# Performance work log

Measured on AMD Instinct MI355X. Metric: run time of the kernel, lower is better.

Reference implementation:

```python
"""Interleaved hybrid decoder trunk: two consecutive pre-RMSNorm residual layers.

Layer i uses token mixer (i mod 2): 0 = S5-style grouped complex-diagonal state-space layer,
1 = FoX forgetting attention. Every layer is followed by a gated ConvFFN channel mixer.
Every sub-layer is modulated by the per-sequence conditioning vector c via adaLN shift/scale/gate.

Inputs:  x (BATCH, SEQ, D_MODEL) float32, c (BATCH, D_MODEL) float32, plus stacked parameters.
Output:  (BATCH, SEQ, D_MODEL).
"""
import jax, jax.numpy as jnp
from jax import lax
import numpy as np

D_MODEL = 1024
BATCH = 2
SEQ = 8192
DEPTH = 2

N_MIXERS = 2
S5_GROUP = 16
S5_GROUPS = D_MODEL // S5_GROUP
S5_STATE = 64
S5_CHUNK = 128
DT_MIN = 1e-3
DT_MAX = 1e-1
FOX_HEADS = 16
FOX_HEAD_DIM = D_MODEL // FOX_HEADS
Q_BLOCK = 128
FGATE_B_LO = 2.0
FGATE_B_HI = 6.0
D_FF = 2816
CONV_W = 3
EPS = 1e-6
N_S5 = (DEPTH + 1) // 2
N_FOX = DEPTH // 2


def rmsnorm(x, g):
    x32 = x.astype(jnp.float32)
    y = x32 * lax.rsqrt(jnp.mean(x32 * x32, axis=-1, keepdims=True) + EPS)
    return (y * g.astype(jnp.float32)).astype(x.dtype)


def adaln_params(c, w, b):
    mod = jax.nn.silu(c) @ w + b
    shift, scale, gate = jnp.split(mod, 3, axis=-1)
    return shift[:, None, :], scale[:, None, :], gate[:, None, :]


def modulate(x, g, shift, scale):
    return rmsnorm(x, g) * (1.0 + scale) + shift


def s5_mixer(h, w_in, lam_re, lam_im, log_dt, b_re, b_im, c_re, c_im, d_skip, w_glu, w_out):
    """h (B,S,D). Groups of 16 channels drive a 64-dim complex diagonal state (MIMO)."""
    f32 = jnp.float32
    Bsz, S, _ = h.shape
    u = h @ w_in
    ug = u.reshape(Bsz, S, S5_GROUPS, S5_GROUP)
    lre = lam_re.astype(f32)
    lim = lam_im.astype(f32)
    dt = jnp.exp(log_dt.astype(f32))[:, None]
    mag = jnp.exp(lre * dt)
    lb_re = mag * jnp.cos(lim * dt)
    lb_im = mag * jnp.sin(lim * dt)
    num_re = lb_re - 1.0
    den = lre * lre + lim * lim
    k_re = (num_re * lre + lb_im * lim) / den
    k_im = (lb_im * lre - num_re * lim) / den
    br = b_re.astype(f32)
    bi = b_im.astype(f32)
    bb_re = k_re[..., None] * br - k_im[..., None] * bi
    bb_im = k_re[..., None] * bi + k_im[..., None] * br
    cr = c_re.astype(f32)
    ci = c_im.astype(f32)

    def combine(left, right):
        a1r, a1i, b1r, b1i = left
        a2r, a2i, b2r, b2i = right
        ar = a2r * a1r - a2i * a1i
        ai = a2r * a1i + a2i * a1r
        b_r = a2r * b1r - a2i * b1i + b2r
        b_i = a2r * b1i + a2i * b1r + b2i
        return ar, ai, b_r, b_i

    def chunk_step(carry, u_c):
        h_re, h_im = carry
        bu_re = jnp.einsum('blgc,gpc->blgp', u_c, bb_re)
        bu_im = jnp.einsum('blgc,gpc->blgp', u_c, bb_im)
        bu_re = bu_re.at[:, 0].add(lb_re * h_re - lb_im * h_im)
        bu_im = bu_im.at[:, 0].add(lb_re * h_im + lb_im * h_re)
        a_re = jnp.broadcast_to(lb_re, bu_re.shape)
        a_im = jnp.broadcast_to(lb_im, bu_im.shape)
        _, _, hs_re, hs_im = lax.associative_scan(combine, (a_re, a_im, bu_re, bu_im), axis=1)
        y = jnp.einsum('blgp,gcp->blgc', hs_re, cr) - jnp.einsum('blgp,gcp->blgc', hs_im, ci)
        return (hs_re[:, -1], hs_im[:, -1]), y

    n_chunks = S // S5_CHUNK
    u_chunks = ug.reshape(Bsz, n_chunks, S5_CHUNK, S5_GROUPS, S5_GROUP).transpose(1, 0, 2, 3, 4)
    h0 = (jnp.zeros((Bsz, S5_GROUPS, S5_STATE), f32), jnp.zeros((Bsz, S5_GROUPS, S5_STATE), f32))
    _, ys = lax.scan(chunk_step, h0, u_chunks)
    y = ys.transpose(1, 0, 2, 3, 4).reshape(Bsz, S, D_MODEL)
    y = y + d_skip.astype(f32) * u.astype(f32)
    y = jax.nn.gelu(y)
    y = y * jax.nn.sigmoid(y @ w_glu.astype(f32))
    return (y @ w_out.astype(f32)).astype(h.dtype)


def fox_mixer(h, w_in, b_f, w_out):
    """Forgetting attention: logit[t,s] = q_t.k_s/sqrt(d) + sum_{s<j<=t} log f_j, causal."""
    f32 = jnp.float32
    Bsz, S, _ = h.shape
    proj = h @ w_in
    q = proj[..., :D_MODEL].reshape(Bsz, S, FOX_HEADS, FOX_HEAD_DIM) * (FOX_HEAD_DIM ** -0.5)
    k = proj[..., D_MODEL:2 * D_MODEL].reshape(Bsz, S, FOX_HEADS, FOX_HEAD_DIM)
    v = proj[..., 2 * D_MODEL:3 * D_MODEL].reshape(Bsz, S, FOX_HEADS, FOX_HEAD_DIM)
    f_logit = proj[..., 3 * D_MODEL:]
    log_f = jax.nn.log_sigmoid((f_logit + b_f).astype(f32))
    F = lax.cumsum(log_f, axis=1).transpose(0, 2, 1)
    n_q = S // Q_BLOCK
    q_blocks = q.reshape(Bsz, n_q, Q_BLOCK, FOX_HEADS, FOX_HEAD_DIM).transpose(1, 0, 3, 2, 4)
    F_blocks = F.reshape(Bsz, FOX_HEADS, n_q, Q_BLOCK).transpose(2, 0, 1, 3)
    k_pos = jnp.arange(S)

    def attend_block(args):
        qi, q_blk, Fq = args
        s = jnp.einsum('bhqd,bshd->bhqs', q_blk, k).astype(f32)
        s = s + Fq[..., None] - F[:, :, None, :]
        q_pos = qi * Q_BLOCK + jnp.arange(Q_BLOCK)
        causal = k_pos[None, :] <= q_pos[:, None]
        s = jnp.where(causal, s, -jnp.inf)
        p = jax.nn.softmax(s, axis=-1)
        return jnp.einsum('bhqs,bshd->bqhd', p.astype(v.dtype), v)

    o = lax.map(attend_block, (jnp.arange(n_q), q_blocks, F_blocks))
    o = o.transpose(1, 0, 2, 3, 4).reshape(Bsz, S, D_MODEL)
    return o @ w_out


def conv_ffn(h, w_up, conv_w, conv_b, w_down):
    """Gated MLP with causal depthwise conv (width 3) on the activated branch."""
    up = h @ w_up
    a, b = jnp.split(up, 2, axis=-1)
    S = a.shape[1]
    ap = jnp.pad(a, ((0, 0), (CONV_W - 1, 0), (0, 0)))
    a_conv = conv_b
    for i in range(CONV_W):
        a_conv = a_conv + ap[:, i:i + S] * conv_w[i]
    return (jax.nn.silu(a_conv) * b) @ w_down


def setup_inputs(seed: int = 0) -> dict:
    key = jax.random.key(seed)
    ks = jax.random.split(key, 32)
    f32 = jnp.float32
    D, G, P, Cg, H, F = D_MODEL, S5_GROUPS, S5_STATE, S5_GROUP, FOX_HEADS, D_FF
    nrm = lambda k, shape, s: jax.random.normal(k, shape, f32) * s
    x = nrm(ks[0], (BATCH, SEQ, D), 1.0)
    c = nrm(ks[1], (BATCH, D), 1.0)
    norm_g = 1.0 + nrm(ks[2], (DEPTH, 2, D), 0.01)
    ada_w = nrm(ks[3], (DEPTH, 2, D, 3 * D), 0.5 * D ** -0.5)
    ada_b = nrm(ks[4], (DEPTH, 2, 3 * D), 0.01)
    s5_w_in = nrm(ks[5], (N_S5, D, D), D ** -0.5)
    s5_lam_re = -0.5 + nrm(ks[6], (N_S5, G, P), 0.01)
    s5_lam_im = jnp.pi * jnp.arange(P, dtype=f32) + nrm(ks[7], (N_S5, G, P), 0.01)
    s5_log_dt = jax.random.uniform(ks[8], (N_S5, G), f32, np.log(DT_MIN), np.log(DT_MAX))
    s5_b_re = nrm(ks[9], (N_S5, G, P, Cg), (2.0 * Cg) ** -0.5)
    s5_b_im = nrm(ks[10], (N_S5, G, P, Cg), (2.0 * Cg) ** -0.5)
    s5_c_re = nrm(ks[11], (N_S5, G, Cg, P), (2.0 * P) ** -0.5)
    s5_c_im = nrm(ks[12], (N_S5, G, Cg, P), (2.0 * P) ** -0.5)
    s5_d = nrm(ks[13], (N_S5, D), 1.0)
    s5_w_glu = nrm(ks[14], (N_S5, D, D), D ** -0.5)
    s5_w_out = nrm(ks[15], (N_S5, D, D), D ** -0.5)
    fox_w_in = nrm(ks[16], (N_FOX, D, 3 * D + H), D ** -0.5)
    fox_b_f = jax.random.uniform(ks[17], (N_FOX, H), f32, FGATE_B_LO, FGATE_B_HI)
    fox_w_out = nrm(ks[18], (N_FOX, D, D), D ** -0.5)
    ffn_w_up = nrm(ks[19], (DEPTH, D, 2 * F), D ** -0.5)
    ffn_conv_w = nrm(ks[20], (DEPTH, CONV_W, F), CONV_W ** -0.5)
    ffn_conv_b = nrm(ks[21], (DEPTH, F), 0.01)
    ffn_w_down = nrm(ks[22], (DEPTH, F, D), F ** -0.5)
    final_g = 1.0 + nrm(ks[23], (D,), 0.01)
    return {"x": x, "c": c, "norm_g": norm_g, "ada_w": ada_w, "ada_b": ada_b,
            "s5_w_in": s5_w_in, "s5_lam_re": s5_lam_re, "s5_lam_im": s5_lam_im,
            "s5_log_dt": s5_log_dt, "s5_b_re": s5_b_re, "s5_b_im": s5_b_im,
            "s5_c_re": s5_c_re, "s5_c_im": s5_c_im, "s5_d": s5_d,
            "s5_w_glu": s5_w_glu, "s5_w_out": s5_w_out,
            "fox_w_in": fox_w_in, "fox_b_f": fox_b_f, "fox_w_out": fox_w_out,
            "ffn_w_up": ffn_w_up, "ffn_conv_w": ffn_conv_w, "ffn_conv_b": ffn_conv_b,
            "ffn_w_down": ffn_w_down, "final_g": final_g}


def reference(x, c, norm_g, ada_w, ada_b,
              s5_w_in, s5_lam_re, s5_lam_im, s5_log_dt, s5_b_re, s5_b_im,
              s5_c_re, s5_c_im, s5_d, s5_w_glu, s5_w_out,
              fox_w_in, fox_b_f, fox_w_out,
              ffn_w_up, ffn_conv_w, ffn_conv_b, ffn_w_down, final_g):
    h = x
    for i in range(DEPTH):
        j = i // N_MIXERS
        shift, scale, gate = adaln_params(c, ada_w[i, 0], ada_b[i, 0])
        hn = modulate(h, norm_g[i, 0], shift, scale)
        if i % N_MIXERS == 0:
            m = s5_mixer(hn, s5_w_in[j], s5_lam_re[j], s5_lam_im[j], s5_log_dt[j],
                         s5_b_re[j], s5_b_im[j], s5_c_re[j], s5_c_im[j], s5_d[j],
                         s5_w_glu[j], s5_w_out[j])
        else:
            m = fox_mixer(hn, fox_w_in[j], fox_b_f[j], fox_w_out[j])
        h = (h + gate * m).astype(x.dtype)
        shift, scale, gate = adaln_params(c, ada_w[i, 1], ada_b[i, 1])
        hn = modulate(h, norm_g[i, 1], shift, scale)
        f = conv_ffn(hn, ffn_w_up[i], ffn_conv_w[i], ffn_conv_b[i], ffn_w_down[i])
        h = (h + gate * f).astype(x.dtype)
    return rmsnorm(h, final_g)
```

## Files before the change

kernel.hip:

```cpp
#include <hip/hip_runtime.h>
#include <hip/hip_cooperative_groups.h>
#include <cstdio>
#include <cstdint>
__device__ __forceinline__ int opaque_tid() { int t; asm volatile("v_mov_b32 %0, %1" : "=v"(t) : "v"((int)threadIdx.x)); return t; }
namespace pg8 {
#define PG8_LAS __attribute__((address_space(3)))
typedef unsigned short bf16_t;
typedef short bf16x8 __attribute__((ext_vector_type(8)));
typedef float f32x4 __attribute__((ext_vector_type(4)));
typedef unsigned u32x4 __attribute__((ext_vector_type(4)));
constexpr int BM = 256, BK = 64, HALF = 128, HTB = HALF * BK * 2  , STAGE_BYTES = 8 * HTB, NXCD = 8, WGM = 8;

__host__ __device__ __forceinline__ int lds_byte(int r, int c) { const int st = (r >> 4) * 2 + (c >> 5), rr = r & 15, cc = c & 31, ob = rr * 64 + cc * 2; return st * 1024 + (ob ^ (((ob >> 9) & 1) << 5)); }
__host__ __device__ __forceinline__ void stage_rc(int b, int& R, int& C) { const int st = b / 1024, sb = b % 1024, swz = sb ^ (((sb >> 9) & 1) << 5); R = (st >> 1) * 16 + swz / 64; C = (st & 1) * 32 + (swz % 64) / 2; }
__host__ __device__ __forceinline__ int perm32(int rho) { const int n = rho >> 4, i = rho & 15; return 8 * (i >> 2) + 4 * n + (i & 3); }

struct Unit { int pm, pn; };
struct Gemm { const bf16_t* A; const bf16_t* Bt; int M, N, K, lda; };

struct StaticOrder {
    int nM, nN, nwg, G, c;
    __host__ __device__ void init(int M, int N, int G_, int c_) { nM = M / BM; nN = N / BM; nwg = nM * nN; G = G_; c = c_; }
    __host__ __device__ bool next(int i, Unit& u) const {
        const long L = (long)i * G + c; if (L >= nwg) return false;
// ... 462 lines not shown
  #define DMA_V(t,slot) glds16(vsrc+(long)(t)*KVBLK*DM,(unsigned)__builtin_amdgcn_readfirstlane(vdst+(slot)))
  const int vb0=(int)(lds0+LDS_V)+((lane>>4)&1)*32+(lane&3)*8+(4*hi+((lane&15)>>2))*64;
  const char*Kbase=shm+LDS_K; bf16x8 kf[8];
  const lds_cptr shm3=(lds_cptr)shm; const lds_cptr kp0=shm3+LDS_K+hi*1024+r32*16; const lds_cptr vp0=shm3+LDS_V+((lane>>4)&1)*32+(lane&3)*8+(4*hi+((lane&15)>>2))*64;
  const int NT=(q0+QB)/KVBLK;
  typedef __attribute__((address_space(3))) f32x4v* lds_f4p;
  if(do_bias){ const int nkeys=SEQ; const int e0=tid*16; const bool act=e0<nkeys;
    f32x4v v0={0.f,0.f,0.f,0.f},v1=v0,v2=v0,v3=v0;
    if(act){ const f32x4v*src=reinterpret_cast<const f32x4v*>(NLF+(size_t)(b*NHEAD+h)*SEQ+e0); v0=src[0];v1=src[1];v2=src[2];v3=src[3]; }
    v0[1]+=v0[0];v0[2]+=v0[1];v0[3]+=v0[2]; v1[0]+=v0[3];v1[1]+=v1[0];v1[2]+=v1[1];v1[3]+=v1[2]; v2[0]+=v1[3];v2[1]+=v2[0];v2[2]+=v2[1];v2[3]+=v2[2]; v3[0]+=v2[3];v3[1]+=v3[0];v3[2]+=v3[1];v3[3]+=v3[2];
    const float tot=v3[3]; float x=tot;
    #pragma unroll
    for(int o=1;o<64;o<<=1){ const float y=__shfl_up(x,o); if(lane>=o)x+=y; }
    if(lane==63)wsf[0]=x;
    asm volatile("s_waitcnt vmcnt(0) lgkmcnt(0)\n\ts_barrier":::"memory");
    float offs=x-tot;
    #pragma unroll
    for(int w=0;w<NW;++w){ const float wt=((const float*)(shm+LDS_WS))[w*64]; if(w<wid)offs+=wt; }
    if(act){ lds_f4p dst=(lds_f4p)(shm+LDS_FB)+tid*4; dst[0]=v0+offs;dst[1]=v1+offs;dst[2]=v2+offs;dst[3]=v3+offs; }
    asm volatile("s_waitcnt vmcnt(0) lgkmcnt(0)\n\ts_barrier":::"memory");
  }
  const lds_f4p fbq=(lds_f4p)(shm+LDS_FB)+hi;
  #define LDBIAS(C0,C1,t) do{ const lds_f4p fp_=fbq+16*(t); const f32x4v a0_=fp_[0],a1_=fp_[2],a2_=fp_[4],a3_=fp_[6],b0_=fp_[8],b1_=fp_[10],b2_=fp_[12],b3_=fp_[14]; \
    _Pragma("unroll") for(int r_=0;r_<4;++r_){ C0[r_]=a0_[r_]-mhat;C0[4+r_]=a1_[r_]-mhat;C0[8+r_]=a2_[r_]-mhat;C0[12+r_]=a3_[r_]-mhat; C1[r_]=b0_[r_]-mhat;C1[4+r_]=b1_[r_]-mhat;C1[8+r_]=b2_[r_]-mhat;C1[12+r_]=b3_[r_]-mhat; } }while(0)
  #define LDB_LOAD(C0,C1,t) do{ const lds_f4p fp_=fbq+16*(t); const f32x4v a0_=fp_[0],a1_=fp_[2],a2_=fp_[4],a3_=fp_[6],b0_=fp_[8],b1_=fp_[10],b2_=fp_[12],b3_=fp_[14]; \
    _Pragma("unroll") for(int r_=0;r_<4;++r_){ C0[r_]=a0_[r_];C0[4+r_]=a1_[r_];C0[8+r_]=a2_[r_];C0[12+r_]=a3_[r_]; C1[r_]=b0_[r_];C1[4+r_]=b1_[r_];C1[8+r_]=b2_[r_];C1[12+r_]=b3_[r_]; } }while(0)
  #define LDB_SUB(C0,C1) do{ _Pragma("unroll") for(int r_=0;r_<16;++r_){ C0[r_]-=mhat; C1[r_]-=mhat; } }while(0)
  DMA_K(0,0);DMA_V(0,0);DMA_K(1,SLOTB);
  bf16x8 qr[4];
  #pragma unroll
  for(int d0=0;d0<4;++d0)qr[d0]=*reinterpret_cast<const bf16x8*>(&Qw[(long)r32*DM+d0*16+hi*8]);
  float mhat=0.f,l_reg=0.f;f32x16 o[2];o[0]=f32x16{};o[1]=f32x16{};
  const int qrel=wid*QBLK+r32;
  #define CMASK(P0,P1,t) do{int jb_=(t)-(NT-4); if(jb_>=0)cmask(P0,P1,jb_,qrel,hi);}while(0)
  bool resc=false;
  #define START(P0,P1) do{ const float rm=rowmax(P0,P1); resc=false; \
    { const float dl=rm; mhat=fadd_s(mhat,dl); \
      _Pragma("unroll") for(int r=0;r<16;++r){P0[r]=fsub_s(P0[r],dl);P1[r]=fsub_s(P1[r],dl);} \
      } \
    _Pragma("unroll") for(int r=0;r<16;++r)P0[r]=__builtin_amdgcn_exp2f(P0[r]); }while(0)
  #define RESC() do{ if(resc){ asm volatile("s_waitcnt lgkmcnt(0)":::"memory"); \
      _Pragma("unroll") for(int d_=0;d_<2;++d_) _Pragma("unroll") for(int r=0;r<16;++r)o[d_][r]*=wsf[crow(r,hi)]; } }while(0)
  f32x16 pA0,pA1,pB0,pB1;
  int sl_prev=0,sl_cur=0,sl_next=SLOTB;
  #define ROT() do{sl_prev=sl_cur;sl_cur=sl_next;sl_next=(sl_next==(NSLOT-1)*SLOTB)?0:sl_next+SLOTB;}while(0)
  DMA_K(2,2*SLOTB);
  WAIT_BAR(3);
  { f32x16 cA0,cA1; LDBIAS(cA0,cA1,0); qkt(pA0,pA1,Kbase,qr,cA0,cA1,r32,hi); } asm volatile("s_nop 15\n\ts_nop 7":"+v"(pA0),"+v"(pA1));CMASK(pA0,pA1,0);
  START(pA0,pA1);
  _Pragma("unroll") for(int r=0;r<16;++r)pA1[r]=__builtin_amdgcn_exp2f(pA1[r]);
  WAIT_BAR(0);
  DMA_K(3,0);DMA_V(1,SLOTB);
  ROT();
  kload8(kf,kp0+sl_cur);
  LDB_LOAD(pB0,pB1,1);
  WAIT_BAR(2);
  s16x4 vlo[8],vhi[8]; u32x4 pw0,pw1,pw2,pw3;
  #define PKW(P,B) cvtpk_s(P[B],P[B+1])
  #define PAF(k) __builtin_bit_cast(bf16x8,pw##k)
  #define VFR(i) (bf16x8){vlo[i][0],vlo[i][1],vlo[i][2],vlo[i][3],vhi[i][0],vhi[i][1],vhi[i][2],vhi[i][3]}
  #define PIN(x) asm volatile("":"+v"(x))
  #define MX3(a,b,c) __builtin_fmaxf(__builtin_fmaxf((a),(b)),(c))
  #define GAPA(MF,A0,A1,A2,A3,W0,W1,PW,CX) do{ MF; sacc+=A0; sacc+=A1; sacc+=A2; sacc+=A3; PIN(sacc); W0; W1; PIN(PW); asm volatile(""::"v"(CX)); SBAR(); }while(0)
  #define EX(v) __builtin_amdgcn_exp2f(v)
  #define GAPB(MF,X,B) do{ MF; X[B]=EX(X[B]); X[B+1]=EX(X[B+1]); X[B+2]=EX(X[B+2]); X[B+3]=EX(X[B+3]); PIN(X); SBAR(); }while(0)
  #define VRD(i) do{ vlo[i]=vtr(vp_+(((i)>>2)*4096+((i)&3)*1024)); vhi[i]=vtr(vp_+(((i)>>2)*4096+((i)&3)*1024+512)); }while(0)
  #define KRD(G,j) do{ if(G){ kload2(kf,kp0+sl_next,j); SBAR(); } }while(0)
  #define STEP(C0,C1,P0,P1,t,GK,GV,GL) do{ SBAR(); \
    LDB_SUB(C0,C1); asm volatile("":"+v"(C0),"+v"(C1)); SBAR(); \
    const lds_cptr vp_=vp0+sl_prev; \
    VRD(0); SBAR(); float sacc=(P0[0]+P0[1]); \
    GAPA(C0=__builtin_amdgcn_mfma_f32_32x32x16_bf16(kf[0],qr[0],C0,0,0,0), P0[2],P0[3],P0[4],P0[5],     pw0[0]=PKW(P0,0), pw0[1]=PKW(P0,2), pw0,C0); \
    VRD(4); SBAR(); GAPA(C1=__builtin_amdgcn_mfma_f32_32x32x16_bf16(kf[1],qr[0],C1,0,0,0), P0[6],P0[7],P0[8],P0[9],     pw0[2]=PKW(P0,4), pw0[3]=PKW(P0,6), pw0,C1); \
    VRD(1); SBAR(); GAPA(C0=__builtin_amdgcn_mfma_f32_32x32x16_bf16(kf[2],qr[1],C0,0,0,0),   P0[10],P0[11],P0[12],P0[13], pw1[0]=PKW(P0,8), pw1[1]=PKW(P0,10), pw1,C0); \
    VRD(5); SBAR(); GAPA(C1=__builtin_amdgcn_mfma_f32_32x32x16_bf16(kf[3],qr[1],C1,0,0,0),   P0[14],P0[15],P1[0],P1[1],   pw1[2]=PKW(P0,12),pw1[3]=PKW(P0,14), pw1,C1); \
    VRD(2); SBAR(); GAPA(C0=__builtin_amdgcn_mfma_f32_32x32x16_bf16(kf[4],qr[2],C0,0,0,0),   P1[2],P1[3],P1[4],P1[5],     pw2[0]=PKW(P1,0), pw2[1]=PKW(P1,2), pw2,C0); \
    VRD(6); SBAR(); GAPA(C1=__builtin_amdgcn_mfma_f32_32x32x16_bf16(kf[5],qr[2],C1,0,0,0),   P1[6],P1[7],P1[8],P1[9],     pw2[2]=PKW(P1,4), pw2[3]=PKW(P1,6), pw2,C1); \
    VRD(3); SBAR(); GAPA(C0=__builtin_amdgcn_mfma_f32_32x32x16_bf16(kf[6],qr[3],C0,0,0,0),   P1[10],P1[11],P1[12],P1[13], pw3[0]=PKW(P1,8), pw3[1]=PKW(P1,10), pw3,C0); \
    VRD(7); SBAR(); GAPA(C1=__builtin_amdgcn_mfma_f32_32x32x16_bf16(kf[7],qr[3],C1,0,0,0),   P1[14],P1[15],0.f,0.f,       pw3[2]=PKW(P1,12),pw3[3]=PKW(P1,14), pw3,C1); \
    l_reg+=sacc; \
    LDB_LOAD(P0,P1,(t)+1); \
    if(GK){DMA_K((t)+3,sl_cur);} if(GV){DMA_V((t)+1,sl_next);} \
    CMASK(C0,C1,t); \
    SBAR(); \
    o[0]=__builtin_amdgcn_mfma_f32_32x32x16_bf16(PAF(0),VFR(0),o[0],0,0,0); o[1]=__builtin_amdgcn_mfma_f32_32x32x16_bf16(PAF(0),VFR(4),o[1],0,0,0); \
    asm volatile(""::"v"(o[0]),"v"(o[1])); SBAR();     \
    { float a=MX3(C0[0],C0[1],C1[0]),b=MX3(C0[2],C0[3],C1[1]); a=MX3(a,C1[2],C1[3]); \
      _Pragma("unroll") for(int r=4;r<16;r+=4){a=MX3(a,C0[r],C0[r+1]);b=MX3(b,C0[r+2],C0[r+3]);a=MX3(a,C1[r],C1[r+1]);b=MX3(b,C1[r+2],C1[r+3]);} \
      float rm=__builtin_fmaxf(a,b); { auto rr=__builtin_amdgcn_permlane32_swap(__float_as_uint(rm),__float_as_uint(rm),false,false); rm=__builtin_fmaxf(__uint_as_float(rr[0]),__uint_as_float(rr[1])); } \
      resc=false; \
      if(__builtin_expect(__any(rm>(float)THRL),0)){ const float dl=__builtin_fmaxf(rm,0.f); mhat+=dl; \
        _Pragma("unroll") for(int r=0;r<16;++r){C0[r]-=dl;C1[r]-=dl;} \
        const float f=__builtin_amdgcn_exp2f(-dl); l_reg*=f; if(hi==0)wsf[r32]=f; resc=true; } } \
    SBAR(); \
    KRD(GL,0); o[0]=__builtin_amdgcn_mfma_f32_32x32x16_bf16(PAF(1),VFR(1),o[0],0,0,0); C0[0]=EX(C0[0]);C0[1]=EX(C0[1]);C0[2]=EX(C0[2]);C0[3]=EX(C0[3]);C0[4]=EX(C0[4]);C0[5]=EX(C0[5]); PIN(C0); SBAR(); \
    KRD(GL,1); o[1]=__builtin_amdgcn_mfma_f32_32x32x16_bf16(PAF(1),VFR(5),o[1],0,0,0); C0[6]=EX(C0[6]);C0[7]=EX(C0[7]);C0[8]=EX(C0[8]);C0[9]=EX(C0[9]);C0[10]=EX(C0[10]);C0[11]=EX(C0[11]); PIN(C0); SBAR(); \
    KRD(GL,2); o[0]=__builtin_amdgcn_mfma_f32_32x32x16_bf16(PAF(2),VFR(2),o[0],0,0,0); C0[12]=EX(C0[12]);C0[13]=EX(C0[13]);C0[14]=EX(C0[14]);C0[15]=EX(C0[15]);C1[0]=EX(C1[0]); PIN(C0); PIN(C1); SBAR(); \
    KRD(GL,3); o[1]=__builtin_amdgcn_mfma_f32_32x32x16_bf16(PAF(2),VFR(6),o[1],0,0,0); C1[1]=EX(C1[1]);C1[2]=EX(C1[2]);C1[3]=EX(C1[3]);C1[4]=EX(C1[4]);C1[5]=EX(C1[5]); PIN(C1); SBAR(); \
    o[0]=__builtin_amdgcn_mfma_f32_32x32x16_bf16(PAF(3),VFR(3),o[0],0,0,0); C1[6]=EX(C1[6]);C1[7]=EX(C1[7]);C1[8]=EX(C1[8]);C1[9]=EX(C1[9]);C1[10]=EX(C1[10]); PIN(C1); SBAR(); \
    o[1]=__builtin_amdgcn_mfma_f32_32x32x16_bf16(PAF(3),VFR(7),o[1],0,0,0); C1[11]=EX(C1[11]);C1[12]=EX(C1[12]);C1[13]=EX(C1[13]);C1[14]=EX(C1[14]);C1[15]=EX(C1[15]); PIN(C1); SBAR(); \
    }while(0)
  int t=1;
  #undef CMASK
  #define CMASK(P0,P1,t) do{}while(0)
  for(;t+5<NT;t+=2){
    STEP(pB0,pB1,pA0,pA1,t,true,true,true);     WAIT_BAR(2); RESC(); ROT();
    STEP(pA0,pA1,pB0,pB1,t+1,true,true,true);   WAIT_BAR(2); RESC(); ROT();
  }
  #undef CMASK
  #define CMASK(P0,P1,t) do{int jb_=(t)-(NT-4); if(jb_>=0)cmask(P0,P1,jb_,qrel,hi);}while(0)
  #define ENDW(tt) do{ if((tt)+3<NT){WAIT_BAR(2);} else if((tt)+2<NT){WAIT_BAR(1);} else {WAIT_BAR(0);} }while(0)
  for(;t+1<NT;t+=2){
    STEP(pB0,pB1,pA0,pA1,t,(t+3<NT),(t+1<NT),(t+1<NT));       ENDW(t);   RESC(); ROT();
    STEP(pA0,pA1,pB0,pB1,t+1,(t+4<NT),(t+2<NT),(t+2<NT));     ENDW(t+1); RESC(); ROT();
  }
  STEP(pB0,pB1,pA0,pA1,NT-1,false,false,false); RESC();
  { float sacc=pB0[0]+pB0[1]; _Pragma("unroll") for(int r=2;r<16;++r)sacc+=pB0[r]; _Pragma("unroll") for(int r=0;r<16;++r)sacc+=pB1[r]; l_reg+=sacc;
    pw0=(u32x4){PKW(pB0,0),PKW(pB0,2),PKW(pB0,4),PKW(pB0,6)};pw1=(u32x4){PKW(pB0,8),PKW(pB0,10),PKW(pB0,12),PKW(pB0,14)};pw2=(u32x4){PKW(pB1,0),PKW(pB1,2),PKW(pB1,4),PKW(pB1,6)};pw3=(u32x4){PKW(pB1,8),PKW(pB1,10),PKW(pB1,12),PKW(pB1,14)};
    SBAR(); pv(o,vb0+sl_cur,PAF(0),PAF(1),PAF(2),PAF(3)); }
  #undef PKW
  #undef PAF
  #undef VFR
  #undef PIN
  #undef MX3
  #undef GAPA
  #undef GAPB
  #undef EX
  #undef VRD
  #undef KRD
  #undef STEP
  #undef ENDW
  {auto rr=__builtin_amdgcn_permlane32_swap(__float_as_uint(l_reg),__float_as_uint(l_reg),false,false);l_reg=__uint_as_float(rr[0])+__uint_as_float(rr[1]);}
  if(hi==0)wsf[32+r32]=l_reg;asm volatile("s_waitcnt lgkmcnt(0)":::"memory");
  float rli[16];
  #pragma unroll
  for(int r=0;r<16;++r)rli[r]=__builtin_amdgcn_rcpf(wsf[32+crow(r,hi)]);
  bf16*Ow=O+(rowbase+q0+wid*QBLK)*DM+h*D;
  { bf16*stg=(bf16*)(shm+LDS_OST)+wid*2048;
    #pragma unroll
    for(int r=0;r<16;++r){const int orow=crow(r,hi);
      #pragma unroll
      for(int d0=0;d0<2;++d0)stg[orow*64+d0*32+r32]=__float2bfloat16(o[d0][r]*rli[r]);}
    asm volatile("s_waitcnt lgkmcnt(0)":::"memory");
    #pragma unroll
    for(int i=0;i<4;++i){const int row=i*8+(lane>>3),ch=lane&7; const u32x4 v=*(const u32x4*)(stg+row*64+ch*8); ATTN_STORE16(Ow+(long)row*DM+ch*8,v);} }
  asm volatile("s_waitcnt lgkmcnt(0)\n\ts_barrier":::"memory");
  #undef DMA_K
  #undef DMA_V
  #undef LDBIAS
  #undef LDB_LOAD
  #undef LDB_SUB
  #undef CMASK
  #undef START
  #undef RESC
  #undef ROT
}
constexpr int ATTN_LDS_BYTES=LDS_BYTES;
struct AttnTensors { const bf16* Q; const bf16* K; const bf16* V; bf16* O; const float* NLF; };
struct AttnUnit { int bh; int qb; };
struct StaticOrder {
  int vcu;
  __device__ __forceinline__ explicit StaticOrder(int grid,int block):vcu((block%8)*(grid/8)+block/8){}
  __device__ __forceinline__ bool next(int i,AttnUnit&u)const{ if(i>=4)return false; const int s=vcu&7; u.bh=vcu>>3; u.qb=(i==0)?s:(i==1)?15-s:(i==2)?16+s:31-s; return true; }
  __device__ __forceinline__ void a_ready(const AttnUnit&)const{}
  __device__ __forceinline__ void done(const AttnUnit&)const{}
};
template<class Sched,int THRL=8> __device__ __forceinline__ void attn_phase(char*lds,const AttnTensors&T,const Sched&S){
  AttnUnit u; int prev_bh=-1;
  for(int i=0;S.next(i,u);++i){ S.a_ready(u); attn_unit<THRL>(u.bh/NHEAD,u.bh%NHEAD,u.qb,T.Q,T.K,T.V,T.O,T.NLF,lds,(i==0)||(u.bh!=prev_bh)); prev_bh=u.bh; S.done(u); }
}
#undef SBAR
#undef WAIT_BAR
}
namespace cg = cooperative_groups;
#define GAS __attribute__((address_space(1)))
#define LAS __attribute__((address_space(3)))
typedef unsigned short bf16;
typedef unsigned v4u __attribute__((ext_vector_type(4)));
typedef unsigned v2u __attribute__((ext_vector_type(2)));
typedef float f32x4 __attribute__((ext_vector_type(4)));
typedef float f32x16 __attribute__((ext_vector_type(16)));
typedef short bf16x8 __attribute__((ext_vector_type(8)));
#define LDS_WAIT() asm volatile("s_waitcnt lgkmcnt(0)" ::: "memory")
__device__ __forceinline__ unsigned f2bf(float f) { unsigned u = __builtin_bit_cast(unsigned, f); return (u + 0x7fffu + ((u >> 16) & 1u)) >> 16; }
__device__ __forceinline__ unsigned pk2(float lo, float hi) { return f2bf(lo) | (f2bf(hi) << 16); }
__device__ __forceinline__ float bflo(unsigned w) { return __uint_as_float(w << 16); }
__device__ __forceinline__ float bfhi(unsigned w) { return __uint_as_float(w & 0xffff0000u); }

constexpr int NWAVES = 8;
constexpr int BATCH = 2, SEQ = 8192, D = 1024, M = BATCH * SEQ;
constexpr int FF = 2816, FF2 = 2 * FF;
constexpr int NQKV = 3328, NQKV_SRC = 3088;
constexpr int S5_LC = 256, S5_NCH = SEQ / S5_LC;
constexpr float RMS_EPS = 1e-6f;
constexpr int MODS = 3 * D;

constexpr size_t MiB = 1u << 20;
constexpr size_t WS_BAR = 0, WS_PCNT = 16384, BAR_BYTES = 32768;
constexpr size_t WS_XBUF = 512 * 1024;
constexpr size_t WS_MOD = 1 * MiB;
constexpr size_t WS_LAM = WS_MOD + 128 * 1024;
constexpr size_t WS_BF  = WS_LAM + 128 * 1024;
constexpr size_t WS_CF  = WS_BF + 256 * 1024;
constexpr size_t WS_RS = 2 * MiB;
constexpr size_t WS_SW = 2 * MiB + 256 * 1024;
constexpr size_t WS_W1 = 64 * MiB + 110 * MiB;
constexpr size_t WS_NLF = 3 * MiB;
constexpr size_t WS_SC  = 4 * MiB;
constexpr size_t WS_WUP = 6 * MiB, WS_WDN = 17 * MiB, WS_WC = 23 * MiB, WS_WA = 25 * MiB, WS_WB = 27 * MiB, WS_WQKV = 25 * MiB;
constexpr size_t WS_XN = 32 * MiB;
constexpr size_t WS_BIG = 64 * MiB;
constexpr size_t WS_END = 240 * MiB;
static_assert(WS_CF + 512 * 1024 <= WS_NLF && WS_WQKV + (size_t)NQKV * D * 2 <= WS_XN && WS_WDN + (size_t)D * FF * 2 <= WS_WC && WS_WUP + (size_t)FF2 * D * 2 <= WS_WDN, "ws map");
static_assert(WS_BIG + (size_t)M * FF2 * 2 <= WS_END, "ws map");

constexpr int RING_BYTES = 131072, LDS_BYTES = 147456;
static_assert(attn_body::ATTN_LDS_BYTES <= RING_BYTES, "attention LDS");

__device__ __forceinline__ float wave_sum(float v) {
#pragma unroll
    for (int o = 1; o < 64; o <<= 1) v += __shfl_xor(v, o);
    return v;
}
__device__ __forceinline__ void transpose_item(const float* W, int ldw, int nblk, int K, bf16* WT, int row_off, LAS float* scr, int item, int lane, int ilv = 0) {
    const int kb = item / nblk, nb = item % nblk, k0 = 64 * kb, n0 = 32 * nb;
    const int n0d = (ilv == 0) ? n0 : (n0 < ilv ? 256 * (n0 >> 7) + (n0 & 127) : 256 * ((n0 - ilv) >> 7) + 128 + ((n0 - ilv) & 127));
#pragma unroll 8
    for (int i = 0; i < 32; ++i) { const int kk = 2 * i + (lane >> 5); scr[kk * 33 + (lane & 31)] = W[(size_t)(k0 + kk) * ldw + n0 + (lane & 31)]; }
    LDS_WAIT(); asm volatile("" ::: "memory");
    const int c = lane & 7;
#pragma unroll
    for (int j = 0; j < 4; ++j) { const int n = (lane >> 3) + 8 * j; const LAS float* s = scr + (8 * c) * 33 + n;
        v4u o; o.x = pk2(s[0 * 33], s[1 * 33]); o.y = pk2(s[2 * 33], s[3 * 33]); o.z = pk2(s[4 * 33], s[5 * 33]); o.w = pk2(s[6 * 33], s[7 * 33]);
        *(GAS v4u*)(WT + (size_t)(row_off + n0d + n) * K + k0 + 8 * c) = o; }
    LDS_WAIT(); asm volatile("" ::: "memory");
}
__device__ __forceinline__ void norm_mod_phase(const float* X, bf16* XN, const float* g, const float* mod  , int gw, int NGW, int lane) {
    for (int b = 0; b < BATCH; ++b) {
        f32x4 gs[4], sh[4];
#pragma unroll
        for (int j = 0; j < 4; ++j) { const f32x4 gg = ((const f32x4*)g)[lane + 64 * j]; const f32x4 sc = ((const f32x4*)(mod + b * MODS + D))[lane + 64 * j];
            gs[j] = gg * (sc + 1.0f); sh[j] = ((const f32x4*)(mod + b * MODS))[lane + 64 * j]; }
        for (int t = gw; t < SEQ; t += NGW) { const size_t row = (size_t)b * SEQ + t;
            const f32x4* xr = (const f32x4*)(X + row * D) + lane; f32x4 v[4]; float s = 0.f;
#pragma unroll
            for (int j = 0; j < 4; ++j) { v[j] = xr[64 * j]; s += (v[j].x * v[j].x + v[j].y * v[j].y) + (v[j].z * v[j].z + v[j].w * v[j].w); }
            const float rstd = 1.0f / sqrtf(wave_sum(s) * (1.0f / D) + RMS_EPS);
            v2u* o8 = (v2u*)(XN + row * D) + lane;
#pragma unroll
            for (int j = 0; j < 4; ++j) { const f32x4 y = v[j] * rstd * gs[j] + sh[j]; v2u w; w.x = pk2(y.x, y.y); w.y = pk2(y.z, y.w); o8[64 * j] = w; }
        }
    }
}
__device__ __forceinline__ void final_norm_phase(float* X, const float* g, int gw, int NGW, int lane) {
    f32x4 gs[4];
#pragma unroll
    for (int j = 0; j < 4; ++j) gs[j] = ((const f32x4*)g)[lane + 64 * j];
    for (int row = gw; row < M; row += NGW) {
        f32x4* xr = (f32x4*)(X + (size_t)row * D) + lane; f32x4 v[4]; float s = 0.f;
#pragma unroll
        for (int j = 0; j < 4; ++j) { v[j] = xr[64 * j]; s += (v[j].x * v[j].x + v[j].y * v[j].y) + (v[j].z * v[j].z + v[j].w * v[j].w); }
        const float rstd = 1.0f / sqrtf(wave_sum(s) * (1.0f / D) + RMS_EPS);
#pragma unroll
        for (int j = 0; j < 4; ++j) xr[64 * j] = v[j] * rstd * gs[j];
    }
}
__device__ __forceinline__ void conv_phase(bf16* AB, const float* cw, const float* cb, int gw, int NGW, int lane) {
    constexpr int RB = 16, NRB = M / RB, NCB = 6, NCH = FF / 8;
    for (int it = gw; it < NRB * NCB; it += NGW) {
        const int cbk = it % NCB, rb = it / NCB, ch = cbk * 64 + lane; if (ch >= NCH) continue;
        const int f0 = ch * 8, r0 = rb * RB, t0 = r0 & (SEQ - 1);
        const f32x4 w0a = *(const f32x4*)(cw + f0), w0b = *(const f32x4*)(cw + f0 + 4), w1a = *(const f32x4*)(cw + FF + f0), w1b = *(const f32x4*)(cw + FF + f0 + 4),
                    w2a = *(const f32x4*)(cw + 2 * FF + f0), w2b = *(const f32x4*)(cw + 2 * FF + f0 + 4), cba = *(const f32x4*)(cb + f0), cbb = *(const f32x4*)(cb + f0 + 4);
        f32x4 p2a = {0.f, 0.f, 0.f, 0.f}, p2b = p2a, p1a = p2a, p1b = p2a;
        bf16* base = AB + (size_t)r0 * FF2 + f0;
        if (t0 != 0) { const v4u q2 = *(const v4u*)(base - 2 * (size_t)FF2), q1 = *(const v4u*)(base - (size_t)FF2);
            p2a = (f32x4){bflo(q2.x), bfhi(q2.x), bflo(q2.y), bfhi(q2.y)}; p2b = (f32x4){bflo(q2.z), bfhi(q2.z), bflo(q2.w), bfhi(q2.w)};
            p1a = (f32x4){bflo(q1.x), bfhi(q1.x), bflo(q1.y), bfhi(q1.y)}; p1b = (f32x4){bflo(q1.z), bfhi(q1.z), bflo(q1.w), bfhi(q1.w)}; }
#pragma unroll 4
        for (int i = 0; i < RB; ++i) { bf16* rp = base + (size_t)i * FF2;
// ... 170 lines not shown
            __builtin_amdgcn_fence(__ATOMIC_ACQUIRE, "agent");
            xb_add(&bar[XB_XGEN(b.x)], 1u);
            asm volatile("s_waitcnt vmcnt(0)" ::: "memory");
        } else {
            XB_SPIN(xb_ld(&bar[XB_XGEN(b.x)]) == gen, bar);
            __builtin_amdgcn_fence(__ATOMIC_ACQUIRE, "agent");
            asm volatile("s_waitcnt vmcnt(0)" ::: "memory");
        }
    }
    __syncthreads();
}

constexpr int N_PHASES = 15;
#ifndef MK_PER_PHASE
#define MK_PER_PHASE 0
#endif
__device__ __forceinline__ void fgate_rows(const bf16* XNp, const bf16* Wf, const float* rs, const float* swf  , const float* bfg, float* nlf, int gw, int NGW, int lane) {
    const int r16 = lane & 15, kq = lane >> 4;
    for (int it = gw; it < M / 16; it += NGW) {
        const bf16* ap = XNp + (size_t)(it * 16 + r16) * D + kq * 8; const bf16* bp = Wf + (size_t)r16 * D + kq * 8;
        f32x4 acc = {0.f, 0.f, 0.f, 0.f};
#pragma unroll 8
        for (int ks = 0; ks < D / 32; ++ks) { const bf16x8 a = *(const bf16x8*)(ap + ks * 32), b = *(const bf16x8*)(bp + ks * 32); acc = __builtin_amdgcn_mfma_f32_16x16x32_bf16(a, b, acc, 0, 0, 0); }
        const int h = r16; const int bb = (it * 16) >> 13; const float add = swf[(size_t)bb * 3328 + h] + bfg[h];
#pragma unroll
        for (int i = 0; i < 4; ++i) { const int row = it * 16 + 4 * kq + i, t = row & 8191; const float x = acc[i] * pg8::rstd_of(rs + row) + add;
            const float e = __expf(-fabsf(x)); const float sp = fmaxf(-x, 0.0f) + ((e < 1e-3f) ? e * (1.0f - e * (0.5f - e * 0.33333333f)) : __logf(1.0f + e));
            nlf[(size_t)(bb * 16 + h) * 8192 + t] = sp * 1.4426950408889634f; }
    }
}
__device__ __forceinline__ void shiftw_rows(const bf16* WT, int N, const float* shift0, float* SW, int gw, int NGW, int lane) {
    f32x4 s0[4], s1[4];
#pragma unroll
    for (int j = 0; j < 4; ++j) { s0[j] = ((const f32x4*)shift0)[lane * 4 + j]; s1[j] = ((const f32x4*)(shift0 + MODS))[lane * 4 + j]; }
    for (int n = gw; n < N; n += NGW) { const v4u* wp = (const v4u*)(WT + (size_t)n * D) + lane * 2; const v4u q0 = wp[0], q1 = wp[1];
        const f32x4 w0 = {bflo(q0.x), bfhi(q0.x), bflo(q0.y), bfhi(q0.y)}, w1 = {bflo(q0.z), bfhi(q0.z), bflo(q0.w), bfhi(q0.w)}, w2 = {bflo(q1.x), bfhi(q1.x), bflo(q1.y), bfhi(q1.y)}, w3 = {bflo(q1.z), bfhi(q1.z), bflo(q1.w), bfhi(q1.w)};
        const f32x4 p0 = w0 * s0[0] + w1 * s0[1] + w2 * s0[2] + w3 * s0[3], p1 = w0 * s1[0] + w1 * s1[1] + w2 * s1[2] + w3 * s1[3];
        const float r0 = wave_sum((p0[0] + p0[1]) + (p0[2] + p0[3])), r1 = wave_sum((p1[0] + p1[1]) + (p1[2] + p1[3]));
        if (lane == 0) { SW[n] = r0; SW[N + n] = r1; } }
}
struct Args { const float* in[24]; float* out; unsigned char* ws; int ph_lo, ph_hi; };
#define ws (args.ws)
#define x_in (args.in[0])
#define cvec (args.in[1])
#define norm_g (args.in[2])
#define ada_w (args.in[3])
#define ada_b (args.in[4])
#define out (args.out)
#define MOD ((float*)(ws + WS_MOD))
#define MODS_(s) (MOD + (size_t)(s) * 2 * MODS)
#define LAM ((float*)(ws + WS_LAM))
#define BFm ((bf16x8*)(ws + WS_BF))
#define CFm ((bf16x8*)(ws + WS_CF))
#define NLF ((float*)(ws + WS_NLF))
#define SC ((float*)(ws + WS_SC))
#define RS_(k) ((float*)(ws + WS_RS) + (size_t)(k) * M)
#define SW_UP_(L) ((float*)(ws + WS_SW + ((L) == 0 ? 0 : 128 * 1024)))
#define SW_QKV ((float*)(ws + WS_SW + 64 * 1024))
#define W_A ((bf16*)(ws + WS_WA))
#define W_B ((bf16*)(ws + WS_WB))
#define W_C_(L) ((bf16*)(ws + ((L) == 0 ? WS_WC : WS_W1 + 7 * MiB)))
#define W_UP_(L) ((bf16*)(ws + ((L) == 0 ? WS_WUP : WS_W1 + 9 * MiB)))
#define W_DN_(L) ((bf16*)(ws + ((L) == 0 ? WS_WDN : WS_W1 + 20 * MiB)))
#define W_QKV ((bf16*)(ws + WS_W1))
#define XN ((bf16*)(ws + WS_XN))
#define BIG ((bf16*)(ws + WS_BIG))
#define FIXA ((float*)(ws + WS_BIG + 88 * MiB))
#define FIXB ((float*)(ws + WS_BIG + 94 * MiB))
#define HALO ((float*)(ws + WS_BIG + 100 * MiB))
#define HBF ((bf16*)(ws + WS_BIG + 136 * MiB))
#define T0 BIG
#define T1 (BIG + (size_t)M * D)
#define T2 (BIG + 2 * (size_t)M * D)
#define RUN(k) (lo <= (k) && (k) < hi)
#define SEAM(k) do { if (RUN(k) && RUN((k) + 1)) xcd_barrier(bar); } while (0)
#define IDS() const int tid = opaque_tid(), lane = tid & 63, wave = __builtin_amdgcn_readfirstlane(tid >> 6), gw = vcu * NWAVES + wave; (void)gw; (void)lane; LAS float* scr = (LAS float*)(lds + wave * 16384); (void)scr
#define hin ((L == 0) ? x_in : (const float*)out)
template <int L> __device__ __forceinline__ void layer_phases(const Args& args, const XcdBarrier& bar, LAS unsigned char* lds, unsigned char* lds_raw, const int G, const int bid, const int vcu, const int NGW, const int lo, const int hi) {
        const int pf = (L == 0) ? 7 : 12;
        if (L == 0) {
            if (RUN(2)) { pg8::Gemm g{XN, W_A, M, D, D, D}; pg8::StaticOrder S; S.init(M, D, G, bid); pg8::EpiBf16<0> E{T0, D, nullptr, 0, 0, 1.f};
                pg8::gemm_phase<pg8::EpiBf16<0>, pg8::StaticOrder, true, true>(lds, g, S, E); }
            SEAM(2);
            if (RUN(3)) { IDS(); s5_scan<false>(lds, T0, T1, SC, LAM, BFm, CFm, args.in[13], bid, G, wave, lane); }
            SEAM(3);
            if (RUN(4)) { IDS(); s5_scan<true>(lds, T0, T1, SC, LAM, BFm, CFm, args.in[13], bid, G, wave, lane); }
            SEAM(4);
            if (RUN(5)) { pg8::Gemm g{T1, W_B, M, D, D, D}; pg8::StaticOrder S; S.init(M, D, G, bid); pg8::EpiGlu E{T1, T2, D};
                pg8::gemm_phase<pg8::EpiGlu, pg8::StaticOrder, true, true>(lds, g, S, E); }
            SEAM(5);
            if (RUN(6)) { pg8::Gemm g{T2, W_C_(0), M, D, D, D}; pg8::StaticOrder S; S.init(M, D, G, bid);
                pg8::EpiResNorm<false> E{x_in, HBF, D, MODS_(0) + 2 * D, MODS, norm_g + (size_t)1 * D, MODS_(1) + D, XN, RS_(0)};
                pg8::gemm_phase<pg8::EpiResNorm<false>, pg8::StaticOrder, true, true>(lds, g, S, E); }
            SEAM(6);
        } else {
            if (RUN(9)) { pg8::Gemm g{XN, W_QKV, M, 3072, D, D}; pg8::StaticOrder S; S.init(M, 3072, G, bid);
                pg8::EpiQkvF E{T0, (size_t)M * D, attn_body::C2, args.in[17], NLF, RS_(1), SW_QKV};
                pg8::gemm_phase<pg8::EpiQkvF, pg8::StaticOrder, true, true>(lds, g, S, E);
                { IDS(); fgate_rows(XN, W_QKV + (size_t)3072 * D, RS_(1), SW_QKV + 3072, args.in[17], NLF, gw, NGW, lane); } }
            SEAM(9);
            if (RUN(10)) { const attn_body::AttnTensors AT{(const attn_body::bf16*)T0, (const attn_body::bf16*)T1, (const attn_body::bf16*)T2, (attn_body::bf16*)T0, NLF};
                const attn_body::StaticOrder S(G, bid); attn_body::attn_phase<attn_body::StaticOrder, 96>((char*)lds_raw, AT, S); }
            SEAM(10);
            if (RUN(11)) { pg8::Gemm g{T0, W_C_(1), M, D, D, D}; pg8::StaticOrder S; S.init(M, D, G, bid);
                pg8::EpiResNorm<true> E{HBF, HBF, D, MODS_(2) + 2 * D, MODS, norm_g + (size_t)3 * D, MODS_(3) + D, XN, RS_(2)};
                pg8::gemm_phase<pg8::EpiResNorm<true>, pg8::StaticOrder, true, true>(lds, g, S, E); }
            SEAM(11);
        }
        if (RUN(pf)) { pg8::Gemm g{XN, W_UP_(L), M, FF2, D, D}; pg8::StaticOrder S; S.init(M, FF2, G, bid);
            pg8::EpiConvGate E{BIG, FIXA, FIXB, HALO, args.in[20] + (size_t)L * 3 * FF, args.in[21] + (size_t)L * FF, FF, RS_(L == 0 ? 0 : 2), SW_UP_(L)};
            pg8::gemm_phase<pg8::EpiConvGate, pg8::StaticOrder, true, true>(lds, g, S, E);
            if (L == 0) {
                IDS(); const int rem = S.nwg % G; const bool idle = (rem == 0) || bid >= rem; const int nidle = (rem == 0) ? G : G - rem, gwl = ((rem == 0) ? bid : bid - rem) * NWAVES + wave, NGL = nidle * NWAVES;
                if (idle) {
                    constexpr int I_SQ = (D / 64) * (D / 32), I_UP = (D / 64) * (FF2 / 32), I_DN = (FF / 64) * (D / 32), I_QKV = (D / 64) * (3072 / 32);
                    constexpr int NITEMS = I_SQ + I_UP + 2 * I_DN + I_QKV;
                    for (int it = gwl; it < NITEMS; it += NGL) { int r = it;
                        if (r < I_DN) { transpose_item(args.in[22], D, D / 32, FF, W_DN_(0), 0, scr, r, lane); continue; } r -= I_DN;
                        if (r < I_QKV) { transpose_item(args.in[16], NQKV_SRC, 3072 / 32, D, W_QKV, 0, scr, r, lane); continue; } r -= I_QKV;
                        if (r < I_SQ) { transpose_item(args.in[18], D, D / 32, D, W_C_(1), 0, scr, r, lane); continue; } r -= I_SQ;
                        if (r < I_UP) { transpose_item(args.in[19] + (size_t)D * FF2, FF2, FF2 / 32, D, W_UP_(1), 0, scr, r, lane, FF); continue; } r -= I_UP;
                        transpose_item(args.in[22] + (size_t)FF * D, D, D / 32, FF, W_DN_(1), 0, scr, r, lane); }
                    const float* fox_w_in = args.in[16]; const int gt = gwl * 64 + lane, NGT = NGL * 64;
                    for (int i = gt; i < 16 * D; i += NGT) { const int n = i >> 10, k = i & 1023; W_QKV[(size_t)(3072 + n) * D + k] = (bf16)f2bf(fox_w_in[(size_t)k * NQKV_SRC + 3072 + n]); }
                    for (int i = gt; i < (NQKV - NQKV_SRC) * D / 8; i += NGT) ((v4u*)(W_QKV + (size_t)NQKV_SRC * D))[i] = (v4u){0u, 0u, 0u, 0u};
                } } }
        SEAM(pf);
        if (RUN(pf + 1)) { pg8::Gemm g{BIG, W_DN_(L), M, D, FF, FF}; pg8::StaticOrder S; S.init(M, D, G, bid);
            if (L == 0) { IDS(); shiftw_rows(W_QKV, NQKV, MODS_(2), SW_QKV, gw, NGW, lane); shiftw_rows(W_UP_(1), FF2, MODS_(3), SW_UP_(1), gw, NGW, lane); }
            { IDS(); pg8::Unit uu; for (int i = 0; S.next(i, uu); ++i) ffn_fixup(BIG, FIXA, FIXB, HALO, args.in[20] + (size_t)L * 3 * FF, args.in[21] + (size_t)L * FF, uu.pm, tid);
              asm volatile("s_waitcnt vmcnt(0)" ::: "memory"); __syncthreads(); }
            if (L == 0) { pg8::EpiResNorm<true> E{HBF, HBF, D, MODS_(1) + 2 * D, MODS, norm_g + (size_t)2 * D, MODS_(2) + D, XN, RS_(1)};
                pg8::gemm_phase<pg8::EpiResNorm<true>, pg8::StaticOrder, true, true>(lds, g, S, E); }
            else { pg8::EpiResFinal E{HBF, out, D, MODS_(3) + 2 * D, MODS, args.in[23], (unsigned*)(ws + WS_XBUF), (unsigned*)(ws + WS_PCNT)};
                pg8::gemm_phase<pg8::EpiResFinal, pg8::StaticOrder, false, true>(lds, g, S, E); }
            }
        if (L == 0) SEAM(pf + 1);
    }
__global__ void __launch_bounds__(NWAVES * 64, 2) mk_fwd(Args args) {
    extern __shared__ __attribute__((aligned(16))) unsigned char lds_raw[];
    cg::grid_group grid = cg::this_grid();
    LAS unsigned char* lds = (LAS unsigned char*)lds_raw;
    const int G = gridDim.x, bid = blockIdx.x;
    const int vcu = (G % 8 == 0) ? (bid % 8) * (G / 8) + bid / 8 : bid;
    const int NGW = G * NWAVES;
    const int lo = args.ph_lo, hi = args.ph_hi;
    if (lo < 0) grid.sync();
    volatile LAS unsigned* MISC = (volatile LAS unsigned*)(lds + RING_BYTES + 320);
    if (threadIdx.x < 32) MISC[threadIdx.x] = 0u;
    __syncthreads();
    const XcdBarrier bar = xcd_barrier_post((unsigned*)(ws + WS_BAR), MISC + 8);

    if (RUN(0)) { IDS();
        for (int it = bid; it < 4 * 48; it += G) {
            const int s = it / 48, cb = it % 48, n = 64 * cb + lane;
            const float* wp = ada_w + ((size_t)s * D + 128 * wave) * MODS + n; const float* c0 = cvec + 128 * wave; const float* c1 = cvec + D + 128 * wave;
            float a0 = 0.f, a1 = 0.f;
#pragma unroll 8
            for (int k = 0; k < 128; ++k) { const float wv = wp[(size_t)k * MODS]; const float x0 = c0[k], x1 = c1[k];
                a0 += x0 * __builtin_amdgcn_rcpf(1.0f + __expf(-x0)) * wv; a1 += x1 * __builtin_amdgcn_rcpf(1.0f + __expf(-x1)) * wv; }
            LAS float* red = (LAS float*)lds;
            red[(wave * 2 + 0) * 64 + lane] = a0; red[(wave * 2 + 1) * 64 + lane] = a1;
            __syncthreads();
            if (wave < 2) { float sm = 0.f;
#pragma unroll
                for (int w = 0; w < 8; ++w) sm += red[(w * 2 + wave) * 64 + lane];
                MOD[(size_t)(s * 2 + wave) * MODS + n] = sm + ada_b[s * MODS + n]; }
            __syncthreads();
        }
        {
            constexpr int I_SQ = (D / 64) * (D / 32), I_UP = (D / 64) * (FF2 / 32);
            constexpr int NITEMS = 3 * I_SQ + I_UP;
            for (int it = gw; it < NITEMS; it += NGW) { int r = it;
                if (r < I_SQ) { transpose_item(args.in[5], D, D / 32, D, W_A, 0, scr, r, lane); continue; } r -= I_SQ;
                if (r < I_SQ) { transpose_item(args.in[14], D, D / 32, D, W_B, 0, scr, r, lane); continue; } r -= I_SQ;
                if (r < I_SQ) { transpose_item(args.in[15], D, D / 32, D, W_C_(0), 0, scr, r, lane); continue; } r -= I_SQ;
                transpose_item(args.in[19], FF2, FF2 / 32, D, W_UP_(0), 0, scr, r, lane, FF); }
            const int gt = gw * 64 + lane, NGT = NGW * 64;
            for (int i = gt; i < 3 * M / 4; i += NGT) ((f32x4*)RS_(0))[i] = (f32x4){0.f, 0.f, 0.f, 0.f};
        }
        { const int g = gw - (NGW - 64); if (g >= 0 && g < 64) s5_precompute(g, lane, args.in[6], args.in[7], args.in[8], args.in[9], args.in[10], args.in[11], args.in[12], LAM, BFm, CFm); }
    }
    SEAM(0);
    if (RUN(1)) { IDS();
        norm_mod_phase(x_in, XN, norm_g, MODS_(0), gw, NGW, lane);
        shiftw_rows(W_UP_(0), FF2, MODS_(1), SW_UP_(0), gw, NGW, lane);
    }
    SEAM(1);

    layer_phases<0>(args, bar, lds, lds_raw, G, bid, vcu, NGW, lo, hi);
    layer_phases<1>(args, bar, lds, lds_raw, G, bid, vcu, NGW, lo, hi);
#undef RUN
#undef SEAM
#undef ws
#undef x_in
#undef cvec
#undef norm_g
#undef ada_w
#undef ada_b
#undef out
#undef hin
}

extern "C" void kernel_launch(void* const* d_in, const int* in_sizes, int n_in, void* d_out, int out_size, void* d_ws, size_t ws_size, hipStream_t stream) {
    static int grid = 0;
    if (grid == 0) {
        if (n_in != 24 || in_sizes[0] != M * D || out_size != M * D || ws_size < WS_END) { fprintf(stderr, "kernel_launch: unexpected shapes (n_in %d, in0 %d, out %d, ws %zu)\n", n_in, n_in > 0 ? in_sizes[0] : -1, out_size, ws_size); grid = -1; return; }
        int dev = 0, cus = 0, per_cu = 0;
        if (hipGetDevice(&dev) != hipSuccess || hipDeviceGetAttribute(&cus, hipDeviceAttributeMultiprocessorCount, dev) != hipSuccess) { grid = -1; return; }
        if (hipFuncSetAttribute((const void*)mk_fwd, hipFuncAttributeMaxDynamicSharedMemorySize, LDS_BYTES) != hipSuccess) { fprintf(stderr, "kernel_launch: hipFuncSetAttribute failed\n"); grid = -1; return; }
        if (hipOccupancyMaxActiveBlocksPerMultiprocessor(&per_cu, (const void*)mk_fwd, NWAVES * 64, LDS_BYTES) != hipSuccess || per_cu < 1) { fprintf(stderr, "kernel_launch: occupancy query says %d\n", per_cu); per_cu = 1; }
        (void)hipGetLastError();
        grid = cus * 1;
        if (grid != 256) { fprintf(stderr, "kernel_launch: %d CUs; this kernel is built for 256 (one workgroup per CU); nothing launched\n", grid); grid = -1; return; }
    }
    if (grid < 0) return;
    if (hipMemsetAsync((char*)d_ws + WS_BAR, 0, BAR_BYTES, stream) != hipSuccess) { fprintf(stderr, "kernel_launch: memset failed\n"); return; }
    Args a{};
    for (int i = 0; i < 24; ++i) a.in[i] = (const float*)d_in[i];
    a.out = (float*)d_out; a.ws = (unsigned char*)d_ws;
    void* kargs[] = {&a};
#if MK_PER_PHASE
    for (int k = 0; k < N_PHASES; ++k) { a.ph_lo = k; a.ph_hi = k + 1;
        hipError_t e = hipLaunchCooperativeKernel((const void*)mk_fwd, dim3(grid), dim3(NWAVES * 64), kargs, LDS_BYTES, stream);
        if (e != hipSuccess) { fprintf(stderr, "kernel_launch: launch %d failed: %s\n", k, hipGetErrorString(e)); break; } }
#else
    a.ph_lo = 0; a.ph_hi = N_PHASES;
    hipError_t e = hipLaunchCooperativeKernel((const void*)mk_fwd, dim3(grid), dim3(NWAVES * 64), kargs, LDS_BYTES, stream);
    if (e != hipSuccess) fprintf(stderr, "kernel_launch: cooperative launch failed: %s (grid %d)\n", hipGetErrorString(e), grid);
#endif
}
```

Before: 1.359 ms.

## Interleave attention PV MFMAs with exp, replace grid barrier with flag wait

In the attention inner step, the PV MFMAs that used to run before the row-max/rescale block are now interleaved with the exponentials through GAPB, removing two block barriers. Phase 0's grid-wide seam is replaced by a counter flag: workgroups bump it once the first adaLN modulation block is written, and phase 1 spins on it before the norm/modulate pass. The shiftw_rows work moves from phase 1 into the S5 scan phase. The aim is to cut one global barrier and improve MFMA/VALU overlap. The risk is ordering bugs, since the transpose and precompute outputs from phase 0 are no longer fenced by a barrier before later phases. The spin-wait also has a bounded timeout.

```diff
diff --git a/kernel.hip b/kernel.hip
--- a/kernel.hip
+++ b/kernel.hip
@@ -568,9 +568,6 @@
     LDB_LOAD(P0,P1,(t)+1); \
     if(GK){DMA_K((t)+3,sl_cur);} if(GV){DMA_V((t)+1,sl_next);} \
     CMASK(C0,C1,t); \
-    SBAR(); \
-    o[0]=__builtin_amdgcn_mfma_f32_32x32x16_bf16(PAF(0),VFR(0),o[0],0,0,0); o[1]=__builtin_amdgcn_mfma_f32_32x32x16_bf16(PAF(0),VFR(4),o[1],0,0,0); \
-    asm volatile(""::"v"(o[0]),"v"(o[1])); SBAR();     \
     { float a=MX3(C0[0],C0[1],C1[0]),b=MX3(C0[2],C0[3],C1[1]); a=MX3(a,C1[2],C1[3]); \
       _Pragma("unroll") for(int r=4;r<16;r+=4){a=MX3(a,C0[r],C0[r+1]);b=MX3(b,C0[r+2],C0[r+3]);a=MX3(a,C1[r],C1[r+1]);b=MX3(b,C1[r+2],C1[r+3]);} \
       float rm=__builtin_fmaxf(a,b); { auto rr=__builtin_amdgcn_permlane32_swap(__float_as_uint(rm),__float_as_uint(rm),false,false); rm=__builtin_fmaxf(__uint_as_float(rr[0]),__uint_as_float(rr[1])); } \
@@ -579,12 +576,14 @@
         _Pragma("unroll") for(int r=0;r<16;++r){C0[r]-=dl;C1[r]-=dl;} \
         const float f=__builtin_amdgcn_exp2f(-dl); l_reg*=f; if(hi==0)wsf[r32]=f; resc=true; } } \
     SBAR(); \
-    KRD(GL,0); o[0]=__builtin_amdgcn_mfma_f32_32x32x16_bf16(PAF(1),VFR(1),o[0],0,0,0); C0[0]=EX(C0[0]);C0[1]=EX(C0[1]);C0[2]=EX(C0[2]);C0[3]=EX(C0[3]);C0[4]=EX(C0[4]);C0[5]=EX(C0[5]); PIN(C0); SBAR(); \
-    KRD(GL,1); o[1]=__builtin_amdgcn_mfma_f32_32x32x16_bf16(PAF(1),VFR(5),o[1],0,0,0); C0[6]=EX(C0[6]);C0[7]=EX(C0[7]);C0[8]=EX(C0[8]);C0[9]=EX(C0[9]);C0[10]=EX(C0[10]);C0[11]=EX(C0[11]); PIN(C0); SBAR(); \
-    KRD(GL,2); o[0]=__builtin_amdgcn_mfma_f32_32x32x16_bf16(PAF(2),VFR(2),o[0],0,0,0); C0[12]=EX(C0[12]);C0[13]=EX(C0[13]);C0[14]=EX(C0[14]);C0[15]=EX(C0[15]);C1[0]=EX(C1[0]); PIN(C0); PIN(C1); SBAR(); \
-    KRD(GL,3); o[1]=__builtin_amdgcn_mfma_f32_32x32x16_bf16(PAF(2),VFR(6),o[1],0,0,0); C1[1]=EX(C1[1]);C1[2]=EX(C1[2]);C1[3]=EX(C1[3]);C1[4]=EX(C1[4]);C1[5]=EX(C1[5]); PIN(C1); SBAR(); \
-    o[0]=__builtin_amdgcn_mfma_f32_32x32x16_bf16(PAF(3),VFR(3),o[0],0,0,0); C1[6]=EX(C1[6]);C1[7]=EX(C1[7]);C1[8]=EX(C1[8]);C1[9]=EX(C1[9]);C1[10]=EX(C1[10]); PIN(C1); SBAR(); \
-    o[1]=__builtin_amdgcn_mfma_f32_32x32x16_bf16(PAF(3),VFR(7),o[1],0,0,0); C1[11]=EX(C1[11]);C1[12]=EX(C1[12]);C1[13]=EX(C1[13]);C1[14]=EX(C1[14]);C1[15]=EX(C1[15]); PIN(C1); SBAR(); \
+    GAPB(o[0]=__builtin_amdgcn_mfma_f32_32x32x16_bf16(PAF(0),VFR(0),o[0],0,0,0), C0,0); \
+    GAPB(o[1]=__builtin_amdgcn_mfma_f32_32x32x16_bf16(PAF(0),VFR(4),o[1],0,0,0), C0,4); \
+    KRD(GL,0); GAPB(o[0]=__builtin_amdgcn_mfma_f32_32x32x16_bf16(PAF(1),VFR(1),o[0],0,0,0), C0,8); \
+    KRD(GL,1); GAPB(o[1]=__builtin_amdgcn_mfma_f32_32x32x16_bf16(PAF(1),VFR(5),o[1],0,0,0), C0,12); \
+    KRD(GL,2); GAPB(o[0]=__builtin_amdgcn_mfma_f32_32x32x16_bf16(PAF(2),VFR(2),o[0],0,0,0), C1,0); \
+    KRD(GL,3); GAPB(o[1]=__builtin_amdgcn_mfma_f32_32x32x16_bf16(PAF(2),VFR(6),o[1],0,0,0), C1,4); \
+    GAPB(o[0]=__builtin_amdgcn_mfma_f32_32x32x16_bf16(PAF(3),VFR(3),o[0],0,0,0), C1,8); \
+    GAPB(o[1]=__builtin_amdgcn_mfma_f32_32x32x16_bf16(PAF(3),VFR(7),o[1],0,0,0), C1,12); \
     }while(0)
   int t=1;
   #undef CMASK
@@ -682,6 +681,7 @@
 constexpr int MODS = 3 * D;
 
 constexpr size_t MiB = 1u << 20;
+constexpr int MOD0_FLAG = 3584;
 constexpr size_t WS_BAR = 0, WS_PCNT = 16384, BAR_BYTES = 32768;
 constexpr size_t WS_XBUF = 512 * 1024;
 constexpr size_t WS_MOD = 1 * MiB;
@@ -1018,7 +1018,7 @@
             if (RUN(2)) { pg8::Gemm g{XN, W_A, M, D, D, D}; pg8::StaticOrder S; S.init(M, D, G, bid); pg8::EpiBf16<0> E{T0, D, nullptr, 0, 0, 1.f};
                 pg8::gemm_phase<pg8::EpiBf16<0>, pg8::StaticOrder, true, true>(lds, g, S, E); }
             SEAM(2);
-            if (RUN(3)) { IDS(); s5_scan<false>(lds, T0, T1, SC, LAM, BFm, CFm, args.in[13], bid, G, wave, lane); }
+            if (RUN(3)) { IDS(); shiftw_rows(W_UP_(0), FF2, MODS_(1), SW_UP_(0), gw, NGW, lane); s5_scan<false>(lds, T0, T1, SC, LAM, BFm, CFm, args.in[13], bid, G, wave, lane); }
             SEAM(3);
             if (RUN(4)) { IDS(); s5_scan<true>(lds, T0, T1, SC, LAM, BFm, CFm, args.in[13], bid, G, wave, lane); }
             SEAM(4);
@@ -1102,7 +1102,11 @@
 #pragma unroll
                 for (int w = 0; w < 8; ++w) sm += red[(w * 2 + wave) * 64 + lane];
                 MOD[(size_t)(s * 2 + wave) * MODS + n] = sm + ada_b[s * MODS + n]; }
+            asm volatile("s_waitcnt vmcnt(0)" ::: "memory");
             __syncthreads();
+            if (s == 0 && tid == 0) {
+                __builtin_amdgcn_fence(__ATOMIC_RELEASE, "agent"); asm volatile("s_waitcnt vmcnt(0)" ::: "memory");
+                __hip_atomic_fetch_add((unsigned*)(ws + WS_BAR) + MOD0_FLAG, 1u, __ATOMIC_RELAXED, __HIP_MEMORY_SCOPE_AGENT); }
         }
         {
             constexpr int I_SQ = (D / 64) * (D / 32), I_UP = (D / 64) * (FF2 / 32);
@@ -1117,10 +1121,12 @@
         }
         { const int g = gw - (NGW - 64); if (g >= 0 && g < 64) s5_precompute(g, lane, args.in[6], args.in[7], args.in[8], args.in[9], args.in[10], args.in[11], args.in[12], LAM, BFm, CFm); }
     }
-    SEAM(0);
     if (RUN(1)) { IDS();
+        if (tid == 0) { unsigned* fl = (unsigned*)(ws + WS_BAR) + MOD0_FLAG;
+            for (unsigned sp = 0; sp < (1u << 22); ++sp) { if (__hip_atomic_load(fl, __ATOMIC_RELAXED, __HIP_MEMORY_SCOPE_AGENT) >= 48u) break; __builtin_amdgcn_s_sleep(2); }
+            __builtin_amdgcn_fence(__ATOMIC_ACQUIRE, "agent"); asm volatile("s_waitcnt vmcnt(0)" ::: "memory"); }
+        __syncthreads();
         norm_mod_phase(x_in, XN, norm_g, MODS_(0), gw, NGW, lane);
-        shiftw_rows(W_UP_(0), FF2, MODS_(1), SW_UP_(0), gw, NGW, lane);
     }
     SEAM(1);
 
```

Measured after the change: 1.345 ms. Within noise of the previous version (-1.1%).
